# Kernel optimization log

Measured on AMD Instinct MI355X. Metric: run time of the kernel, lower is better.

Reference implementation:

```python
"""Hybrid autoregressive decoder layer with parallel head groups (Hymba-style integration).

Each layer is two adaLN-modulated, post-normalised (DeepNorm) residual sub-layers:
  1) token mixing: one combined input projection whose columns are partitioned among
     head group A = DeepSeek sparse attention (lightning indexer, causal top-k key selection,
        gathered multi-query attention with T5 relative-position bias), and
     head group B = multi-head latent attention (low-rank q and kv, decoupled rotary key);
     group outputs are concatenated over heads and mapped by one output projection;
  2) channel mixing: gated MLP with a causal depthwise width-3 convolution on the gate
     branch between the up-projection and the SiLU.
  x <- LayerNorm(alpha * x + (1 + gate(c)) * sublayer(x * (1 + scale(c)) + shift(c)))
Inputs: x (B,S,D) f32, c (B,D) f32, positions (B,S) int32, per-layer weights stacked on a
leading DEPTH axis, rel_bias (32, A_HEADS) shared by all layers.
Output: (B,S,D).
"""
import math
import jax
import jax.numpy as jnp
from jax import lax
import numpy as np

D_MODEL = 4096
BATCH = 4
SEQ = 2048
DEPTH = 1

A_HEAD_DIM = 128
A_HEADS = D_MODEL // (2 * A_HEAD_DIM)
IDX_HEADS = 32
IDX_HEAD_DIM = 128
IDX_ROPE_DIM = 64
TOPK_MAX = 256
V_HEAD_DIM = 128
B_HEADS = D_MODEL // (2 * V_HEAD_DIM)
Q_LORA_RANK = 1024
KV_LORA_RANK = 512
QK_NOPE_DIM = 128
QK_ROPE_DIM = 64
D_FF = 11008
CONV_WIDTH = 3
REL_BUCKETS = 32
REL_MAX_DIST = 128
ROPE_THETA = 10000.0
Q_BLOCK = 128
LN_EPS = 1e-5
RMS_EPS = 1e-6
NEG_INF = -1e30
DEEPNORM_ALPHA = (2 * DEPTH) ** 0.25
DEEPNORM_BETA = (8 * DEPTH) ** -0.25
MIX_WIDTH = A_HEADS * A_HEAD_DIM + B_HEADS * V_HEAD_DIM
IN_SPLITS = (A_HEADS * A_HEAD_DIM, A_HEAD_DIM, A_HEAD_DIM,
             IDX_HEADS * IDX_HEAD_DIM, IDX_HEAD_DIM, IDX_HEADS,
             Q_LORA_RANK, KV_LORA_RANK, QK_ROPE_DIM)
IN_WIDTH = sum(IN_SPLITS)
SPLIT_POINTS = [int(v) for v in np.cumsum(IN_SPLITS)[:-1]]


def layer_norm(x, g, b):
    xf = x.astype(jnp.float32)
    mu = jnp.mean(xf, axis=-1, keepdims=True)
    var = jnp.mean(jnp.square(xf - mu), axis=-1, keepdims=True)
    y = (xf - mu) * lax.rsqrt(var + LN_EPS)
    return (y * g.astype(jnp.float32) + b.astype(jnp.float32)).astype(x.dtype)


def rms_norm(x, g):
    xf = x.astype(jnp.float32)
    y = xf * lax.rsqrt(jnp.mean(jnp.square(xf), axis=-1, keepdims=True) + RMS_EPS)
    return (y * g.astype(jnp.float32)).astype(x.dtype)


def rope(x, pos):
    half = x.shape[-1] // 2
    freqs = ROPE_THETA ** (-jnp.arange(half, dtype=jnp.float32) / half)
    ang = pos.astype(jnp.float32)[:, :, None] * freqs
    cos = jnp.cos(ang)[:, :, None, :].astype(x.dtype)
    sin = jnp.sin(ang)[:, :, None, :].astype(x.dtype)
    x1, x2 = x[..., :half], x[..., half:]
    return jnp.concatenate([x1 * cos - x2 * sin, x1 * sin + x2 * cos], axis=-1)


def rel_bucket(rel):
    n = jnp.maximum(rel, 0)
    max_exact = REL_BUCKETS // 2
    nf = jnp.maximum(n, 1).astype(jnp.float32)
    large = max_exact + (jnp.log(nf / max_exact) / math.log(REL_MAX_DIST / max_exact)
                         * (REL_BUCKETS - max_exact)).astype(jnp.int32)
    large = jnp.minimum(large, REL_BUCKETS - 1)
    return jnp.where(n < max_exact, n, large)


def dsa_attention(q, k, v, iq, ik, iw, pos, rel_bias):
    B_, S = q.shape[0], q.shape[1]
    topk = min(TOPK_MAX, S // 4)
    nope = IDX_HEAD_DIM - IDX_ROPE_DIM
    iq = jnp.concatenate([iq[..., :nope], rope(iq[..., nope:], pos)], axis=-1)
    ik_h = ik[:, :, None, :]
    ik = jnp.concatenate([ik_h[..., :nope], rope(ik_h[..., nope:], pos)], axis=-1)[:, :, 0, :]
    iw = iw * (IDX_HEADS ** -0.5)
    idx_scale = IDX_HEAD_DIM ** -0.5
    att_scale = A_HEAD_DIM ** -0.5
    key_idx = jnp.arange(S)
    gather = jax.vmap(lambda arr, ii: arr[ii])

    def block(i):
        t0 = i * Q_BLOCK
        qb = lax.dynamic_slice_in_dim(q, t0, Q_BLOCK, axis=1)
        iqb = lax.dynamic_slice_in_dim(iq, t0, Q_BLOCK, axis=1)
        iwb = lax.dynamic_slice_in_dim(iw, t0, Q_BLOCK, axis=1)
        posb = lax.dynamic_slice_in_dim(pos, t0, Q_BLOCK, axis=1)
        tq = t0 + jnp.arange(Q_BLOCK)
        causal = key_idx[None, :] <= tq[:, None]
        dots = jnp.einsum('bthd,bsd->bths', iqb, ik, preferred_element_type=jnp.float32) * idx_scale
        score = jnp.einsum('bths,bth->bts', jax.nn.relu(dots), iwb.astype(jnp.float32))
        score = jnp.where(causal[None], score, NEG_INF)
        _, sel = lax.top_k(score, topk)
        valid = sel <= tq[None, :, None]
        k_sel = gather(k, sel)
        v_sel = gather(v, sel)
        pos_sel = gather(pos, sel)
        bias = rel_bias[rel_bucket(posb[:, :, None] - pos_sel)]
        logits = jnp.einsum('bthd,btkd->bhtk', qb, k_sel, preferred_element_type=jnp.float32) * att_scale
        logits = logits + jnp.transpose(bias, (0, 3, 1, 2)).astype(jnp.float32)
        logits = jnp.where(valid[:, None], logits, NEG_INF)
        p = jax.nn.softmax(logits, axis=-1).astype(v.dtype)
        return jnp.einsum('bhtk,btkd->bthd', p, v_sel)

    out = lax.map(block, jnp.arange(S // Q_BLOCK))
    return jnp.moveaxis(out, 0, 1).reshape(B_, S, A_HEADS * A_HEAD_DIM)


def mla_attention(q_lat, kv_lat, k_rope, pos, q_norm_g, w_uq, kv_norm_g, w_ukv):
    B_, S = q_lat.shape[0], q_lat.shape[1]
    q = (rms_norm(q_lat, q_norm_g) @ w_uq).reshape(B_, S, B_HEADS, QK_NOPE_DIM + QK_ROPE_DIM)
    q = jnp.concatenate([q[..., :QK_NOPE_DIM], rope(q[..., QK_NOPE_DIM:], pos)], axis=-1)
    kv = (rms_norm(kv_lat, kv_norm_g) @ w_ukv).reshape(B_, S, B_HEADS, QK_NOPE_DIM + V_HEAD_DIM)
    k_r = jnp.broadcast_to(rope(k_rope[:, :, None, :], pos), (B_, S, B_HEADS, QK_ROPE_DIM))
    k = jnp.concatenate([kv[..., :QK_NOPE_DIM], k_r], axis=-1)
    v = kv[..., QK_NOPE_DIM:]
    scale = (QK_NOPE_DIM + QK_ROPE_DIM) ** -0.5
    key_idx = jnp.arange(S)

    def block(i):
        t0 = i * Q_BLOCK
        qb = lax.dynamic_slice_in_dim(q, t0, Q_BLOCK, axis=1)
        tq = t0 + jnp.arange(Q_BLOCK)
        logits = jnp.einsum('bthd,bshd->bhts', qb, k, preferred_element_type=jnp.float32) * scale
        logits = jnp.where((key_idx[None, :] <= tq[:, None])[None, None], logits, NEG_INF)
        p = jax.nn.softmax(logits, axis=-1).astype(v.dtype)
        return jnp.einsum('bhts,bshd->bthd', p, v)

    out = lax.map(block, jnp.arange(S // Q_BLOCK))
    return jnp.moveaxis(out, 0, 1).reshape(B_, S, B_HEADS * V_HEAD_DIM)


def causal_dwconv(h, w, b):
    S = h.shape[1]
    hp = jnp.pad(h, ((0, 0), (CONV_WIDTH - 1, 0), (0, 0)))
    out = b
    for j in range(CONV_WIDTH):
        out = out + w[j] * hp[:, j:j + S]
    return out


def conv_glu_ffn(u, w_gate, w_up, conv_w, conv_b, w_down):
    g = causal_dwconv(u @ w_gate, conv_w, conv_b)
    return (jax.nn.silu(g) * (u @ w_up)) @ w_down


def setup_inputs(seed: int = 0) -> dict:
    key = jax.random.key(seed)
    ks = jax.random.split(key, 24)
    f32 = jnp.float32
    L = DEPTH

    def nrm(k, shape, scale):
        return jax.random.normal(k, shape, f32) * scale

    x = nrm(ks[0], (BATCH, SEQ, D_MODEL), 1.0)
    c = nrm(ks[1], (BATCH, D_MODEL), 1.0)
    positions = (jax.random.randint(ks[2], (BATCH, 1), 0, 1024, dtype=jnp.int32)
                 + jnp.arange(SEQ, dtype=jnp.int32)[None, :])
    w_ada = nrm(ks[3], (L, D_MODEL, 6 * D_MODEL), 0.1 * D_MODEL ** -0.5)
    b_ada = nrm(ks[4], (L, 6 * D_MODEL), 0.01)
    col_scale = np.ones((IN_WIDTH,), np.float32)
    v_off = IN_SPLITS[0] + IN_SPLITS[1]
    col_scale[v_off:v_off + A_HEAD_DIM] = DEEPNORM_BETA
    w_in = nrm(ks[5], (L, D_MODEL, IN_WIDTH), D_MODEL ** -0.5) * jnp.asarray(col_scale)
    rel_bias = nrm(ks[6], (REL_BUCKETS, A_HEADS), 0.5)
    q_norm_g = 1.0 + nrm(ks[7], (L, Q_LORA_RANK), 0.02)
    w_uq = nrm(ks[8], (L, Q_LORA_RANK, B_HEADS * (QK_NOPE_DIM + QK_ROPE_DIM)), Q_LORA_RANK ** -0.5)
    kv_norm_g = 1.0 + nrm(ks[9], (L, KV_LORA_RANK), 0.02)
    w_uk = nrm(ks[10], (L, KV_LORA_RANK, B_HEADS, QK_NOPE_DIM), KV_LORA_RANK ** -0.5)
    w_uv = nrm(ks[11], (L, KV_LORA_RANK, B_HEADS, V_HEAD_DIM), DEEPNORM_BETA * KV_LORA_RANK ** -0.5)
    w_ukv = jnp.concatenate([w_uk, w_uv], axis=-1).reshape(L, KV_LORA_RANK, B_HEADS * (QK_NOPE_DIM + V_HEAD_DIM))
    w_o = nrm(ks[12], (L, MIX_WIDTH, D_MODEL), DEEPNORM_BETA * MIX_WIDTH ** -0.5)
    ln1_g = 1.0 + nrm(ks[13], (L, D_MODEL), 0.02)
    ln1_b = nrm(ks[14], (L, D_MODEL), 0.02)
    w_gate = nrm(ks[15], (L, D_MODEL, D_FF), D_MODEL ** -0.5)
    w_up = nrm(ks[16], (L, D_MODEL, D_FF), DEEPNORM_BETA * D_MODEL ** -0.5)
    conv_w = nrm(ks[17], (L, CONV_WIDTH, D_FF), CONV_WIDTH ** -0.5)
    conv_b = nrm(ks[18], (L, D_FF), 0.02)
    w_down = nrm(ks[19], (L, D_FF, D_MODEL), DEEPNORM_BETA * D_FF ** -0.5)
    ln2_g = 1.0 + nrm(ks[20], (L, D_MODEL), 0.02)
    ln2_b = nrm(ks[21], (L, D_MODEL), 0.02)
    return {'x': x, 'c': c, 'positions': positions, 'w_ada': w_ada, 'b_ada': b_ada,
            'w_in': w_in, 'rel_bias': rel_bias, 'q_norm_g': q_norm_g, 'w_uq': w_uq,
            'kv_norm_g': kv_norm_g, 'w_ukv': w_ukv, 'w_o': w_o, 'ln1_g': ln1_g, 'ln1_b': ln1_b,
            'w_gate': w_gate, 'w_up': w_up, 'conv_w': conv_w, 'conv_b': conv_b,
            'w_down': w_down, 'ln2_g': ln2_g, 'ln2_b': ln2_b}


def reference(x, c, positions, w_ada, b_ada, w_in, rel_bias, q_norm_g, w_uq, kv_norm_g, w_ukv,
              w_o, ln1_g, ln1_b, w_gate, w_up, conv_w, conv_b, w_down, ln2_g, ln2_b):
    B_, S = x.shape[0], x.shape[1]
    c_act = jax.nn.silu(c)
    for l in range(DEPTH):
        mod = (c_act @ w_ada[l] + b_ada[l])[:, None, :]
        sh_a, sc_a, g_a, sh_f, sc_f, g_f = jnp.split(mod, 6, axis=-1)
        u = x * (1 + sc_a) + sh_a
        a_q, a_k, a_v, i_q, i_k, i_w, b_ql, b_kvl, b_kr = jnp.split(u @ w_in[l], SPLIT_POINTS, axis=-1)
        y_a = dsa_attention(a_q.reshape(B_, S, A_HEADS, A_HEAD_DIM), a_k, a_v,
                            i_q.reshape(B_, S, IDX_HEADS, IDX_HEAD_DIM), i_k, i_w,
                            positions, rel_bias)
        y_b = mla_attention(b_ql, b_kvl, b_kr, positions, q_norm_g[l], w_uq[l], kv_norm_g[l], w_ukv[l])
        mix = jnp.concatenate([y_a, y_b], axis=-1) @ w_o[l]
        x = layer_norm(DEEPNORM_ALPHA * x + (1 + g_a) * mix, ln1_g[l], ln1_b[l])
        u = x * (1 + sc_f) + sh_f
        y = conv_glu_ffn(u, w_gate[l], w_up[l], conv_w[l], conv_b[l], w_down[l])
        x = layer_norm(DEEPNORM_ALPHA * x + (1 + g_f) * y, ln2_g[l], ln2_b[l])
    return x
```

## Files before the change

kernel.hip:

```cpp
#include <hip/hip_runtime.h>
#include <cstdio>
#include <cstdint>

namespace pg8 {
#define PG8_LAS __attribute__((address_space(3)))
typedef unsigned short bf16_t;
typedef short bf16x8 __attribute__((ext_vector_type(8)));
typedef float f32x4 __attribute__((ext_vector_type(4)));
typedef unsigned u32x4 __attribute__((ext_vector_type(4)));
constexpr int BM = 256, BK = 64, HALF = 128, HTB = HALF * BK * 2  , STAGE_BYTES = 8 * HTB, NXCD = 8, WGM = 8;

__host__ __device__ __forceinline__ int lds_byte(int r, int c) { const int st = (r >> 4) * 2 + (c >> 5), rr = r & 15, cc = c & 31, ob = rr * 64 + cc * 2; return st * 1024 + (ob ^ (((ob >> 9) & 1) << 5)); }
__host__ __device__ __forceinline__ void stage_rc(int b, int& R, int& C) { const int st = b / 1024, sb = b % 1024, swz = sb ^ (((sb >> 9) & 1) << 5); R = (st >> 1) * 16 + swz / 64; C = (st & 1) * 32 + (swz % 64) / 2; }
__host__ __device__ __forceinline__ int perm32(int rho) { const int n = rho >> 4, i = rho & 15; return 8 * (i >> 2) + 4 * n + (i & 3); }

struct Unit { int pm, pn; };
struct Gemm { const bf16_t* A; const bf16_t* Bt; int lda, K; };
typedef int i32x4 __attribute__((ext_vector_type(4)));
typedef int i32x8 __attribute__((ext_vector_type(8)));
__device__ __forceinline__ i32x8 cat8(bf16x8 lo, bf16x8 hi) { return __builtin_shufflevector(__builtin_bit_cast(i32x4, lo), __builtin_bit_cast(i32x4, hi), 0, 1, 2, 3, 4, 5, 6, 7); }

struct StaticOrder {
    int nM, nN, nwg, G, c;
    __host__ __device__ void init(int M, int N, int G_, int c_) { nM = M / BM; nN = N / BM; nwg = nM * nN; G = G_; c = c_; }
    __host__ __device__ bool next(int i, Unit& u) const {
        const long L = (long)i * G + c; if (L >= nwg) return false;
        int wgid = (int)L; { const int q = nwg / NXCD, r = nwg % NXCD, xcd = wgid % NXCD, off = wgid / NXCD; wgid = (xcd < r ? xcd * (q + 1) : r * (q + 1) + (xcd - r) * q) + off; }
        const int nig = WGM * nN, gid = wgid / nig, fm = gid * WGM, gsz = (nM - fm) < WGM ? (nM - fm) : WGM;
        u.pm = fm + ((wgid % nig) % gsz); u.pn = (wgid % nig) / gsz; return true;
    }
    __device__ __forceinline__ void a_ready(const Unit&) const {}
    __device__ __forceinline__ void done(const Unit&) const {}
};

__device__ __forceinline__ unsigned cvt_pk_bf16(float lo, float hi) { unsigned r; asm volatile("v_cvt_pk_bf16_f32 %0, %1, %2" : "=v"(r) : "v"(lo), "v"(hi)); return r; }
__device__ __forceinline__ u32x4 pack8(const f32x4 v0, const f32x4 v1) { u32x4 w; w.x = cvt_pk_bf16(v0[0], v0[1]); w.y = cvt_pk_bf16(v0[2], v0[3]); w.z = cvt_pk_bf16(v1[0], v1[1]); w.w = cvt_pk_bf16(v1[2], v1[3]); return w; }
__device__ __forceinline__ void rope8(f32x4& v0, f32x4& v1, const float* rp) {
    const f32x4 c0 = *(const f32x4*)rp, c1 = *(const f32x4*)(rp + 4);
    float a, b;
    a = v0[0] * c0[0] - v0[1] * c0[1]; b = v0[0] * c0[1] + v0[1] * c0[0]; v0[0] = a; v0[1] = b;
    a = v0[2] * c0[2] - v0[3] * c0[3]; b = v0[2] * c0[3] + v0[3] * c0[2]; v0[2] = a; v0[3] = b;
    a = v1[0] * c1[0] - v1[1] * c1[1]; b = v1[0] * c1[1] + v1[1] * c1[0]; v1[0] = a; v1[1] = b;
    a = v1[2] * c1[2] - v1[3] * c1[3]; b = v1[2] * c1[3] + v1[3] * c1[2]; v1[2] = a; v1[3] = b;
}

struct EpiPlain {
    static constexpr bool PERM = true, AFTER_DRAIN = false;
    bf16_t* O; int ldc;
    __device__ __forceinline__ void operator()(const f32x4 (&acc)[2][2][4][2], const Unit& u, int wr, int wc, int fr, int fq) const {
        const int row0 = u.pm * BM + wr * 64 + fr, col0 = u.pn * BM + wc * 32 + 8 * fq;
#pragma unroll
        for (int ai = 0; ai < 2; ++ai)
#pragma unroll
            for (int m = 0; m < 4; ++m) { bf16_t* rowp = O + (size_t)(row0 + ai * HALF + m * 16) * ldc + col0;
#pragma unroll
                for (int bj = 0; bj < 2; ++bj) *(u32x4*)(rowp + bj * HALF) = pack8(acc[ai][bj][m][0], acc[ai][bj][m][1]); }
    }
};

template <bool F8> struct EpiProj {
    static constexpr bool PERM = true, AFTER_DRAIN = false;
    bf16_t *AQ, *AKV, *IQ, *IKX, *QL, *KVL; float *IW, *RSQQ, *RSQK; const float* ROPE;
    __device__ __forceinline__ void operator()(const f32x4 (&acc)[2][2][4][2], const Unit& u, int wr, int wc, int fr, int fq) const {
        const int pn = F8 ? (u.pn <= 9 ? u.pn : u.pn + 16) : (u.pn < 15 ? u.pn + 10 : 25);
        bf16_t* dst; int pitch, coff, kind = 0; unsigned ropemask = 0u;
        if (pn < 8) { dst = AQ; pitch = 2048; coff = pn * 256; }
        else if (pn == 8) { dst = AKV; pitch = 256; coff = 0; }
        else if (pn < 25) { dst = IQ; pitch = 4096; coff = (pn - 9) * 256; ropemask = 0xAu; }
        else if (pn == 25) { dst = IKX; pitch = 256; coff = 0; ropemask = 0x6u; kind = 3; }
        else if (pn < 30) { dst = QL; pitch = 1024; coff = (pn - 26) * 256; kind = 1; }
        else { dst = KVL; pitch = 512; coff = (pn - 30) * 256; kind = 2; }
        const int row0 = u.pm * BM + wr * 64 + fr, lc0 = wc * 32 + 8 * fq, i0 = 16 * (wc & 1) + 4 * fq;
#pragma unroll
        for (int ai = 0; ai < 2; ++ai)
#pragma unroll
            for (int m = 0; m < 4; ++m) {
                const int row = row0 + ai * HALF + m * 16; float ss = 0.f;
#pragma unroll
                for (int bj = 0; bj < 2; ++bj) {
                    f32x4 v0 = acc[ai][bj][m][0], v1 = acc[ai][bj][m][1];
                    if (F8) { v0 = v0 * (1.0f / 64.0f); v1 = v1 * (1.0f / 64.0f); }
                    if (pn < 8) { v0 = v0 * (0.08838834764831845f * 1.4426950408889634f); v1 = v1 * (0.08838834764831845f * 1.4426950408889634f); }
                    if ((ropemask >> (2 * bj + (wc >> 1))) & 1u) rope8(v0, v1, ROPE + ((size_t)row * 32 + i0) * 2);
                    if (kind == 1 || kind == 2) ss += (v0[0] * v0[0] + v0[1] * v0[1]) + (v0[2] * v0[2] + v0[3] * v0[3]) + (v1[0] * v1[0] + v1[1] * v1[1]) + (v1[2] * v1[2] + v1[3] * v1[3]);
                    if (kind == 3 && bj == 1 && wc == 2) { float* iw = IW + (size_t)row * 32 + 8 * fq; *(f32x4*)iw = v0; *(f32x4*)(iw + 4) = v1; }
                    if (kind == 1 || kind == 2) {
                        int w0 = 0, w1 = 0; w0 = __builtin_amdgcn_cvt_pk_fp8_f32(v0[0], v0[1], w0, false); w0 = __builtin_amdgcn_cvt_pk_fp8_f32(v0[2], v0[3], w0, true);
                        w1 = __builtin_amdgcn_cvt_pk_fp8_f32(v1[0], v1[1], w1, false); w1 = __builtin_amdgcn_cvt_pk_fp8_f32(v1[2], v1[3], w1, true);
                        typedef unsigned u32x2 __attribute__((ext_vector_type(2)));
                        *(u32x2*)((unsigned char*)dst + (size_t)row * pitch + coff + lc0 + bj * HALF) = (u32x2){(unsigned)w0, (unsigned)w1}; }
                    else *(u32x4*)(dst + (size_t)row * pitch + coff + lc0 + bj * HALF) = pack8(v0, v1);
                }
                if (kind == 1 || kind == 2) {
                    ss += __shfl_xor(ss, 16); ss += __shfl_xor(ss, 32);
                    if (fq == 0) { if (kind == 1) RSQQ[(size_t)row * 16 + (pn - 26) * 4 + wc] = ss; else RSQK[(size_t)row * 8 + (pn - 30) * 4 + wc] = ss; }
                }
            }
    }
};

template <bool ISQ> struct EpiUp {
    static constexpr bool PERM = true, AFTER_DRAIN = false;
    bf16_t* O; int ldc; const float* RSQ; const float* ROPE;
    __device__ __forceinline__ void operator()(const f32x4 (&acc)[2][2][4][2], const Unit& u, int wr, int wc, int fr, int fq) const {
        const int row0 = u.pm * BM + wr * 64 + fr, col0 = u.pn * BM + wc * 32 + 8 * fq, i0 = 16 * (wc & 1) + 4 * fq;
#pragma unroll
        for (int ai = 0; ai < 2; ++ai)
#pragma unroll
            for (int m = 0; m < 4; ++m) {
                const int row = row0 + ai * HALF + m * 16; float rs;
                if (ISQ) { const f32x4* p = (const f32x4*)(RSQ + (size_t)row * 16); const f32x4 a = p[0], b = p[1], c = p[2], d = p[3];
                    const float s = ((a[0] + a[1]) + (a[2] + a[3])) + ((b[0] + b[1]) + (b[2] + b[3])) + ((c[0] + c[1]) + (c[2] + c[3])) + ((d[0] + d[1]) + (d[2] + d[3]));
                    rs = (0.07216878364870322f * 1.4426950408889634f / 32.0f) / sqrtf(s * (1.0f / 1024.0f) + 1e-6f); }
                else { const f32x4* p = (const f32x4*)(RSQ + (size_t)row * 8); const f32x4 a = p[0], b = p[1];
                    const float s = ((a[0] + a[1]) + (a[2] + a[3])) + ((b[0] + b[1]) + (b[2] + b[3]));
                    rs = (1.0f / 16.0f) / sqrtf(s * (1.0f / 512.0f) + 1e-6f); }
#pragma unroll
                for (int bj = 0; bj < 2; ++bj) {
                    f32x4 v0 = acc[ai][bj][m][0] * rs, v1 = acc[ai][bj][m][1] * rs;
                    if (ISQ) { if ((4 * u.pn + 2 * bj + (wc >> 1)) % 3 == 2) rope8(v0, v1, ROPE + ((size_t)row * 32 + i0) * 2); }
                    *(u32x4*)(O + (size_t)row * ldc + col0 + bj * HALF) = pack8(v0, v1);
                }
            }
    }
};

struct EpiVT {
    static constexpr bool PERM = true, AFTER_DRAIN = false;
    bf16_t* O; const float* RSQ;
    __device__ __forceinline__ void operator()(const f32x4 (&acc)[2][2][4][2], const Unit& u, int wr, int wc, int fr, int fq) const {
        const int row0 = u.pm * BM + wr * 64 + fr, col0 = u.pn * BM + wc * 32 + 8 * fq;
        f32x4 rs[2][2];
#pragma unroll
        for (int bj = 0; bj < 2; ++bj)
#pragma unroll
            for (int e = 0; e < 8; ++e) { const f32x4* p = (const f32x4*)(RSQ + (size_t)(col0 + bj * HALF + e) * 8); const f32x4 a = p[0], b = p[1];
                const float s = ((a[0] + a[1]) + (a[2] + a[3])) + ((b[0] + b[1]) + (b[2] + b[3]));
                rs[bj][e >> 2][e & 3] = (1.0f / 16.0f) / sqrtf(s * (1.0f / 512.0f) + 1e-6f); }
#pragma unroll
        for (int ai = 0; ai < 2; ++ai)
#pragma unroll
            for (int m = 0; m < 4; ++m) { bf16_t* rowp = O + (size_t)(row0 + ai * HALF + m * 16) * 8192 + col0;
#pragma unroll
                for (int bj = 0; bj < 2; ++bj) *(u32x4*)(rowp + bj * HALF) = pack8(acc[ai][bj][m][0] * rs[bj][0], acc[ai][bj][m][1] * rs[bj][1]); }
    }
};

struct EpiGLU {
    static constexpr bool PERM = true, AFTER_DRAIN = false;
    bf16_t* H; float* GH; float* UPH; const float* cw; const float* cb; PG8_LAS float* halo;
    static __device__ __forceinline__ float shr1(float prev, float cur) { return __builtin_bit_cast(float, __builtin_amdgcn_update_dpp(__builtin_amdgcn_update_dpp(0, __builtin_bit_cast(int, prev), 0x121, 0xf, 0xf, false), __builtin_bit_cast(int, cur), 0x111, 0xf, 0xf, false)); }
    static __device__ __forceinline__ float shr2(float prev, float cur) { return __builtin_bit_cast(float, __builtin_amdgcn_update_dpp(__builtin_amdgcn_update_dpp(0, __builtin_bit_cast(int, prev), 0x122, 0xf, 0xf, false), __builtin_bit_cast(int, cur), 0x112, 0xf, 0xf, false)); }
    __device__ __forceinline__ void operator()(const f32x4 (&acc)[2][2][4][2], const Unit& u, int wr, int wc, int fr, int fq) const {
        constexpr int FFN = 11008;
        const int c0 = u.pn * 128 + wc * 32 + 8 * fq, lc = wc * 32 + 8 * fq;
        float w0[8], w1[8], w2[8], bs[8];
#pragma unroll
        for (int e = 0; e < 8; e += 4) { const f32x4 a = *(const f32x4*)(cw + c0 + e), b = *(const f32x4*)(cw + FFN + c0 + e), d = *(const f32x4*)(cw + 2 * FFN + c0 + e), s = *(const f32x4*)(cb + c0 + e);
#pragma unroll
// ... 179 lines not shown
constexpr int N_PHASES = 11;
#ifndef DSA_NAIVE
#define DSA_NAIVE 0
#endif
#ifndef MK_ONE_LAUNCH
#define MK_ONE_LAUNCH 1
#endif
constexpr float LN_EPS = 1e-5f, ALPHA = 1.189207115002721f;

constexpr size_t MiB = 1u << 20;
constexpr size_t WS_CTL = 0, CTL_ZERO_BYTES = 1 * MiB;
constexpr size_t WS_MOD = 1 * MiB, WS_ROPE = 2 * MiB, WS_RSQQ = 4 * MiB, WS_RSQK = 4 * MiB + 512 * 1024, WS_IW = 5 * MiB, WS_VTA = 6 * MiB, WS_RS1 = 4 * MiB + 768 * 1024  ;
constexpr size_t WS_WIN = 8 * MiB  , WS_WINB = 24 * MiB  , WS_WUQ = 72 * MiB, WS_WUKV = 78 * MiB, WS_WO = 82 * MiB, WS_WGU = 114 * MiB, WS_WD = 286 * MiB;
constexpr size_t WS_U = 372 * MiB, WS_AQ = 436 * MiB, WS_AKV = 468 * MiB, WS_IQ = 472 * MiB, WS_IKX = 536 * MiB, WS_QL = 540 * MiB, WS_KVL = 556 * MiB;
constexpr size_t WS_QB = 564 * MiB, WS_KV = 612 * MiB, WS_KN = 612 * MiB, WS_VT = 644 * MiB, WS_SC = 676 * MiB, WS_MIX = 740 * MiB, WS_Z1 = 804 * MiB, WS_X1 = 932 * MiB;
constexpr size_t WS_GU = 436 * MiB  , WS_GH = 436 * MiB  , WS_UPH = 444 * MiB  , WS_H = 1060 * MiB, WS_U8 = 1232 * MiB  , WS_END = 1264 * MiB;
constexpr int CW_TMO = 0, CW_CODE = 1, CW_BAR = 4096;

constexpr int RING_OFF = 0, RING_BYTES = 131072;
constexpr int LDSCTL_OFF = 135168, MISC_OFF = LDSCTL_OFF + 320;
constexpr int LDS_BYTES = 147456;

#define GAS __attribute__((address_space(1)))
#define LAS __attribute__((address_space(3)))
typedef unsigned short bf16;
typedef unsigned v4u __attribute__((ext_vector_type(4)));
typedef unsigned v2u __attribute__((ext_vector_type(2)));
typedef float f32x4 __attribute__((ext_vector_type(4)));
typedef float f32x2 __attribute__((ext_vector_type(2)));
typedef GAS unsigned gu32;
#define RLX_AGENT __ATOMIC_RELAXED, __HIP_MEMORY_SCOPE_AGENT
// ... 493 lines not shown
    { const float lt = lrun + __shfl_xor(lrun, 32), inv = 16.0f / lt;
      int tq2 = tq; asm volatile("" : "+v"(tq2));
      const unsigned oo = (unsigned)(b * SEQ + tq2) * 4096u + (MODE == 0 ? 2048u + (unsigned)h * 128u : (unsigned)qhead * 128u);
      unsigned char* op = (unsigned char*)MIX + oo;
#pragma unroll
      for (int d = 0; d < 4; ++d)
#pragma unroll
          for (int g = 0; g < 4; ++g) { int wv = 0; wv = __builtin_amdgcn_cvt_pk_fp8_f32(o[d][4 * g] * inv, o[d][4 * g + 1] * inv, wv, false); wv = __builtin_amdgcn_cvt_pk_fp8_f32(o[d][4 * g + 2] * inv, o[d][4 * g + 3] * inv, wv, true);
              *(unsigned*)(op + 32 * d + 8 * g + 4 * hh) = (unsigned)wv; } }
}
#undef ATT_ADVANCE
#undef ATT_TARGET
#undef ATT_POS
}

__device__ __forceinline__ void indexer_unit(Frame& F, int b, int t0) {
    constexpr int KP = 272, KTILE = 64 * KP;
    const int tid = F.tid, lane = F.lane, w = F.wave, l32 = lane & 31, hh = lane >> 5;
    LAS unsigned char* lds = F.lds;
    const bf16* IQ = (const bf16*)(F.ws + WS_IQ); const bf16* IKX = (const bf16*)(F.ws + WS_IKX); const float* IW = (const float*)(F.ws + WS_IW); float* SC = (float*)(F.ws + WS_SC);
    const size_t brow = (size_t)b * SEQ, m0 = brow + t0 + 2 * w;
    att::bf16x8 af[2][8]; float wt[2][16];
#pragma unroll
    for (int tt = 0; tt < 2; ++tt) {
#pragma unroll
        for (int s = 0; s < 8; ++s) af[tt][s] = *(const att::bf16x8*)(IQ + (m0 + tt) * 4096 + l32 * 128 + 16 * s + 8 * hh);
#pragma unroll
        for (int g = 0; g < 4; ++g) { const f32x4 v = *(const f32x4*)(IW + (m0 + tt) * 32 + 8 * g + 4 * hh); wt[tt][4 * g] = v[0]; wt[tt][4 * g + 1] = v[1]; wt[tt][4 * g + 2] = v[2]; wt[tt][4 * g + 3] = v[3]; }
    }
    const int nt = (t0 + 16 + 63) / 64;
// ... 21 lines not shown
                for (int s = 0; s < 8; ++s) acc = __builtin_amdgcn_mfma_f32_32x32x16_bf16(af[tt][s], bfr[s], acc, 0, 0, 0);
                float x = 0.f;
#pragma unroll
                for (int r = 0; r < 16; ++r) x += wt[tt][r] * fmaxf(acc[r], 0.f);
                sc[tt] = x + __shfl_xor(x, 32);
            }
            SC[(m0 + hh) * SEQ + 64 * i + 32 * kb + l32] = hh ? sc[1] : sc[0];
        }
        if (i + 1 < nt) IDX_STORE(i + 1);
        __syncthreads();
    }
#undef IDX_LOAD
#undef IDX_STORE
}
__device__ __forceinline__ void av_transpose(Frame& F, int tile) {
    const bf16* AKV = (const bf16*)(F.ws + WS_AKV); bf16* VTA = (bf16*)(F.ws + WS_VTA);
    LAS unsigned short* T = (LAS unsigned short*)F.lds;
    __syncthreads();
#pragma unroll
    for (int e = 0; e < 2; ++e) { const int tok = F.tid & 63, c = (F.tid >> 6) + 8 * e; const v4u v = *(const v4u*)(AKV + (size_t)(64 * tile + tok) * 256 + 128 + 8 * c);
#pragma unroll
        for (int k = 0; k < 4; ++k) { T[(8 * c + 2 * k) * 72 + tok] = (unsigned short)(v[k] & 0xffffu); T[(8 * c + 2 * k + 1) * 72 + tok] = (unsigned short)(v[k] >> 16); } }
    __syncthreads();
    { const int d = F.tid >> 2, part = F.tid & 3; const LAS v4u* s = (const LAS v4u*)(T + d * 72 + 16 * part);
      v4u* dst = (v4u*)(VTA + (size_t)d * M + 64 * tile + 16 * part); dst[0] = s[0]; dst[1] = s[1]; }
    __syncthreads();
}

struct Args { const float* in[21]; float* out; unsigned char* ws; int ph_lo, ph_hi; };
__global__ void __launch_bounds__(NWAVES * 64, 2) skel_fwd(Args args) {
    extern __shared__ __attribute__((aligned(16))) unsigned char lds[];
    Frame F;
    F.lds = (LAS unsigned char*)lds;
    F.MISC = (volatile LAS unsigned*)(F.lds + MISC_OFF);
    F.tid = threadIdx.x; F.lane = F.tid & 63; F.wave = __builtin_amdgcn_readfirstlane(F.tid >> 6);
    F.G = gridDim.x; { const int bx = blockIdx.x; F.vcu = (F.G % 8 == 0) ? (bx % 8) * (F.G / 8) + bx / 8 : bx; }
    F.ws = args.ws; F.ctl = (gu32*)(args.ws + WS_CTL); F.out = args.out;
#pragma unroll
    for (int i = 0; i < 21; ++i) F.in[i] = args.in[i];
    for (int u = F.tid; u < (LDS_BYTES - LDSCTL_OFF) / 4; u += NWAVES * 64) ((LAS unsigned*)(F.lds + LDSCTL_OFF))[u] = 0u;
    __syncthreads();
    XcdBarrier bar; bar.bar = (unsigned*)(F.ctl + CW_BAR); bar.x = 0; bar.st = nullptr;
    const int lo = args.ph_lo, hi = args.ph_hi;
    if (hi - lo > 1) bar = xcd_barrier_post((unsigned*)(F.ctl + CW_BAR), F.MISC + 8);
#define IN(k) (lo <= (k) && (k) < hi)
#define SEAM(k) do { if (IN(k) && IN((k) + 1)) xcd_barrier(bar); } while (0)
    unsigned char* ws = args.ws;

    if (IN(0)) { p0_prologue(F); SEAM(0); }
    if (IN(1)) { row_pass<1>(F); SEAM(1); }
    if (IN(2)) {
        { pg8::Gemm g{(const bf16*)(ws + WS_U8), (const bf16*)(ws + WS_WIN), D / 2, D / 2}; pg8::StaticOrder S; S.init(M, 4096, F.G, (int)blockIdx.x);
          pg8::EpiProj<true> E{(bf16*)(ws + WS_AQ), (bf16*)(ws + WS_AKV), (bf16*)(ws + WS_IQ), (bf16*)(ws + WS_IKX), (bf16*)(ws + WS_QL), (bf16*)(ws + WS_KVL),
                       (float*)(ws + WS_IW), (float*)(ws + WS_RSQQ), (float*)(ws + WS_RSQK), (const float*)(ws + WS_ROPE)};
          pg8::gemm_phase<pg8::EpiProj<true>, pg8::StaticOrder, true, true, true>(F.lds + RING_OFF, g, S, E); }
        { pg8::Gemm g{(const bf16*)(ws + WS_U), (const bf16*)(ws + WS_WINB), D, D}; pg8::StaticOrder S; S.init(M, 4096, F.G, (int)blockIdx.x);
          pg8::EpiProj<false> E{(bf16*)(ws + WS_AQ), (bf16*)(ws + WS_AKV), (bf16*)(ws + WS_IQ), (bf16*)(ws + WS_IKX), (bf16*)(ws + WS_QL), (bf16*)(ws + WS_KVL),
                       (float*)(ws + WS_IW), (float*)(ws + WS_RSQQ), (float*)(ws + WS_RSQK), (const float*)(ws + WS_ROPE)};
          pg8::gemm_phase<pg8::EpiProj<false>, pg8::StaticOrder, true, true>(F.lds + RING_OFF, g, S, E); }
        SEAM(2);
    }
    if (IN(3)) {
        { pg8::Gemm g{(const bf16*)(ws + WS_QL), (const bf16*)(ws + WS_WUQ), 512, 512}; pg8::StaticOrder S; S.init(M, 3072, F.G, (int)blockIdx.x);
          pg8::EpiUp<true> E{(bf16*)(ws + WS_QB), 3072, (const float*)(ws + WS_RSQQ), (const float*)(ws + WS_ROPE)};
          pg8::gemm_phase<pg8::EpiUp<true>, pg8::StaticOrder, true, true, true>(F.lds + RING_OFF, g, S, E); }
        { pg8::Gemm g{(const bf16*)(ws + WS_KVL), (const bf16*)(ws + WS_WUKV), 256, 256}; pg8::StaticOrder S; S.init(M, 2048, F.G, (int)blockIdx.x);
          pg8::EpiUp<false> E{(bf16*)(ws + WS_KN), 2048, (const float*)(ws + WS_RSQK), nullptr};
          pg8::gemm_phase<pg8::EpiUp<false>, pg8::StaticOrder, true, true, true>(F.lds + RING_OFF, g, S, E); }
        { pg8::Gemm g{(const bf16*)(ws + WS_WUKV) + (size_t)2048 * 256, (const bf16*)(ws + WS_KVL), 256, 256}; pg8::StaticOrder S; S.init(2048, M, F.G, (int)blockIdx.x);
          pg8::EpiVT E{(bf16*)(ws + WS_VT), (const float*)(ws + WS_RSQK)};
          pg8::gemm_phase<pg8::EpiVT, pg8::StaticOrder, true, true, true>(F.lds + RING_OFF, g, S, E); }
        __syncthreads();
        if (blockIdx.x < 128) av_transpose(F, (int)blockIdx.x);
        for (int P = F.vcu; P < 256; P += F.G)     { const int b = P >> 6, j = P & 63; for (int k = 0; k < 2; ++k) indexer_unit(F, b, 16 * (k ? 127 - j : j)); }
        SEAM(3);
    }
    if (IN(4)) {
        for (int P = F.vcu; P < 256; P += F.G)     { const int b = P >> 6, h = (P >> 2) & 15, j = P & 3; for (int k = 0; k < 2; ++k) att::attn_unit<0>(F, b, h, 256 * (k ? 7 - j : j), 0); }
        __syncthreads();
        for (int P = F.vcu; P < 256; P += F.G)     { const int b = P >> 6, j = P & 63;
            __syncthreads();
            for (int k = 0; k < 2; ++k) att::dsa_topk(F, b, 16 * (k ? 127 - j : j), k);
            for (int k = 0; k < 2; ++k) att::attn_unit<1>(F, b, 0, 16 * (k ? 127 - j : j), k); }
        SEAM(4);
    }
    if (IN(5)) {
        pg8::Gemm g{(const bf16*)(ws + WS_MIX), (const bf16*)(ws + WS_WO), D / 2, D / 2};     pg8::StaticOrder S; S.init(M, D, F.G, (int)blockIdx.x);
        pg8::EpiZ<false, 11> E{F.in[I_X], (float*)(ws + WS_Z1), (const float*)(ws + WS_MOD) + 2 * 4096, nullptr, nullptr, nullptr};
        pg8::gemm_phase<pg8::EpiZ<false, 11>, pg8::StaticOrder, true, true, true>(F.lds + RING_OFF, g, S, E);
        SEAM(5);
    }
    if (IN(6)) { row_pass<6>(F); SEAM(6); }
    if (IN(7)) {
        pg8::Gemm g{(const bf16*)(ws + WS_U), (const bf16*)(ws + WS_WGU), D, D}; pg8::StaticOrder S; S.init(M, NGU, F.G, (int)blockIdx.x);
        pg8::EpiGLU E{(bf16*)(ws + WS_H), (float*)(ws + WS_GH), (float*)(ws + WS_UPH), F.in[I_CW], F.in[I_CB], (PG8_LAS float*)(F.lds + RING_BYTES)};
        pg8::gemm_phase<pg8::EpiGLU, pg8::StaticOrder, true, true>(F.lds + RING_OFF, g, S, E);
        SEAM(7);
    }
// ... 37 lines not shown
```

Before: 3.081 ms.

## Switch both attention paths to FP8 operands with scaled MFMA f8f6f4 kernels

Adds an FP8 attention kernel that uses the 32x32x64 f8f6f4 scaled MFMA for QK and PV, and changes the projection and up-projection epilogues to emit FP8 Q, K, V and rope-key buffers with compensating power-of-two scales. The V transpose for head group A now works in bytes, and a separate FP8 rotary-key buffer is added. This halves attention operand bandwidth and LDS traffic and doubles MFMA throughput per instruction. In exchange it loses precision in Q, K, V and the softmax probabilities, and it adds a new scratch region.

Result: faster. 3.020 ms (-2.0%).

```diff
diff --git a/kernel.hip b/kernel.hip
--- a/kernel.hip
+++ b/kernel.hip
@@ -35,6 +35,9 @@
 
 __device__ __forceinline__ unsigned cvt_pk_bf16(float lo, float hi) { unsigned r; asm volatile("v_cvt_pk_bf16_f32 %0, %1, %2" : "=v"(r) : "v"(lo), "v"(hi)); return r; }
 __device__ __forceinline__ u32x4 pack8(const f32x4 v0, const f32x4 v1) { u32x4 w; w.x = cvt_pk_bf16(v0[0], v0[1]); w.y = cvt_pk_bf16(v0[2], v0[3]); w.z = cvt_pk_bf16(v1[0], v1[1]); w.w = cvt_pk_bf16(v1[2], v1[3]); return w; }
+typedef unsigned u32x2 __attribute__((ext_vector_type(2)));
+__device__ __forceinline__ u32x2 pack8f8(const f32x4 v0, const f32x4 v1) { int w0 = 0, w1 = 0; w0 = __builtin_amdgcn_cvt_pk_fp8_f32(v0[0], v0[1], w0, false); w0 = __builtin_amdgcn_cvt_pk_fp8_f32(v0[2], v0[3], w0, true);
+    w1 = __builtin_amdgcn_cvt_pk_fp8_f32(v1[0], v1[1], w1, false); w1 = __builtin_amdgcn_cvt_pk_fp8_f32(v1[2], v1[3], w1, true); return (u32x2){(unsigned)w0, (unsigned)w1}; }
 __device__ __forceinline__ void rope8(f32x4& v0, f32x4& v1, const float* rp) {
     const f32x4 c0 = *(const f32x4*)rp, c1 = *(const f32x4*)(rp + 4);
     float a, b;
@@ -60,7 +63,7 @@
 
 template <bool F8> struct EpiProj {
     static constexpr bool PERM = true, AFTER_DRAIN = false;
-    bf16_t *AQ, *AKV, *IQ, *IKX, *QL, *KVL; float *IW, *RSQQ, *RSQK; const float* ROPE;
+    bf16_t *AQ, *AKV, *IQ, *IKX, *QL, *KVL; float *IW, *RSQQ, *RSQK; const float* ROPE; unsigned char* KR8;
     __device__ __forceinline__ void operator()(const f32x4 (&acc)[2][2][4][2], const Unit& u, int wr, int wc, int fr, int fq) const {
         const int pn = F8 ? (u.pn <= 9 ? u.pn : u.pn + 16) : (u.pn < 15 ? u.pn + 10 : 25);
         bf16_t* dst; int pitch, coff, kind = 0; unsigned ropemask = 0u;
@@ -80,15 +83,13 @@
                 for (int bj = 0; bj < 2; ++bj) {
                     f32x4 v0 = acc[ai][bj][m][0], v1 = acc[ai][bj][m][1];
                     if (F8) { v0 = v0 * (1.0f / 64.0f); v1 = v1 * (1.0f / 64.0f); }
-                    if (pn < 8) { v0 = v0 * (0.08838834764831845f * 1.4426950408889634f); v1 = v1 * (0.08838834764831845f * 1.4426950408889634f); }
+                    if (pn < 8) { v0 = v0 * (8.0f * 0.08838834764831845f * 1.4426950408889634f); v1 = v1 * (8.0f * 0.08838834764831845f * 1.4426950408889634f); }
+                    if (pn == 8 && bj == 0) { v0 = v0 * 0.125f; v1 = v1 * 0.125f; }
                     if ((ropemask >> (2 * bj + (wc >> 1))) & 1u) rope8(v0, v1, ROPE + ((size_t)row * 32 + i0) * 2);
                     if (kind == 1 || kind == 2) ss += (v0[0] * v0[0] + v0[1] * v0[1]) + (v0[2] * v0[2] + v0[3] * v0[3]) + (v1[0] * v1[0] + v1[1] * v1[1]) + (v1[2] * v1[2] + v1[3] * v1[3]);
                     if (kind == 3 && bj == 1 && wc == 2) { float* iw = IW + (size_t)row * 32 + 8 * fq; *(f32x4*)iw = v0; *(f32x4*)(iw + 4) = v1; }
-                    if (kind == 1 || kind == 2) {
-                        int w0 = 0, w1 = 0; w0 = __builtin_amdgcn_cvt_pk_fp8_f32(v0[0], v0[1], w0, false); w0 = __builtin_amdgcn_cvt_pk_fp8_f32(v0[2], v0[3], w0, true);
-                        w1 = __builtin_amdgcn_cvt_pk_fp8_f32(v1[0], v1[1], w1, false); w1 = __builtin_amdgcn_cvt_pk_fp8_f32(v1[2], v1[3], w1, true);
-                        typedef unsigned u32x2 __attribute__((ext_vector_type(2)));
-                        *(u32x2*)((unsigned char*)dst + (size_t)row * pitch + coff + lc0 + bj * HALF) = (u32x2){(unsigned)w0, (unsigned)w1}; }
+                    if (kind == 3 && bj == 1 && wc < 2) *(u32x2*)(KR8 + (size_t)row * 2048 + lc0) = pack8f8(v0 * 0.125f, v1 * 0.125f);
+                    if (kind == 1 || kind == 2 || pn <= 8) *(u32x2*)((unsigned char*)dst + (size_t)row * pitch + coff + lc0 + bj * HALF) = pack8f8(v0, v1);
                     else *(u32x4*)(dst + (size_t)row * pitch + coff + lc0 + bj * HALF) = pack8(v0, v1);
                 }
                 if (kind == 1 || kind == 2) {
@@ -111,15 +112,15 @@
                 const int row = row0 + ai * HALF + m * 16; float rs;
                 if (ISQ) { const f32x4* p = (const f32x4*)(RSQ + (size_t)row * 16); const f32x4 a = p[0], b = p[1], c = p[2], d = p[3];
                     const float s = ((a[0] + a[1]) + (a[2] + a[3])) + ((b[0] + b[1]) + (b[2] + b[3])) + ((c[0] + c[1]) + (c[2] + c[3])) + ((d[0] + d[1]) + (d[2] + d[3]));
-                    rs = (0.07216878364870322f * 1.4426950408889634f / 32.0f) / sqrtf(s * (1.0f / 1024.0f) + 1e-6f); }
+                    rs = (8.0f * 0.07216878364870322f * 1.4426950408889634f / 32.0f) / sqrtf(s * (1.0f / 1024.0f) + 1e-6f); }
                 else { const f32x4* p = (const f32x4*)(RSQ + (size_t)row * 8); const f32x4 a = p[0], b = p[1];
                     const float s = ((a[0] + a[1]) + (a[2] + a[3])) + ((b[0] + b[1]) + (b[2] + b[3]));
-                    rs = (1.0f / 16.0f) / sqrtf(s * (1.0f / 512.0f) + 1e-6f); }
+                    rs = (0.125f / 16.0f) / sqrtf(s * (1.0f / 512.0f) + 1e-6f); }
 #pragma unroll
                 for (int bj = 0; bj < 2; ++bj) {
                     f32x4 v0 = acc[ai][bj][m][0] * rs, v1 = acc[ai][bj][m][1] * rs;
                     if (ISQ) { if ((4 * u.pn + 2 * bj + (wc >> 1)) % 3 == 2) rope8(v0, v1, ROPE + ((size_t)row * 32 + i0) * 2); }
-                    *(u32x4*)(O + (size_t)row * ldc + col0 + bj * HALF) = pack8(v0, v1);
+                    *(u32x2*)((unsigned char*)O + (size_t)row * ldc + col0 + bj * HALF) = pack8f8(v0, v1);
                 }
             }
     }
@@ -140,9 +141,9 @@
 #pragma unroll
         for (int ai = 0; ai < 2; ++ai)
 #pragma unroll
-            for (int m = 0; m < 4; ++m) { bf16_t* rowp = O + (size_t)(row0 + ai * HALF + m * 16) * 8192 + col0;
-#pragma unroll
-                for (int bj = 0; bj < 2; ++bj) *(u32x4*)(rowp + bj * HALF) = pack8(acc[ai][bj][m][0] * rs[bj][0], acc[ai][bj][m][1] * rs[bj][1]); }
+            for (int m = 0; m < 4; ++m) { unsigned char* rowp = (unsigned char*)O + (size_t)(row0 + ai * HALF + m * 16) * 8192 + col0;
+#pragma unroll
+                for (int bj = 0; bj < 2; ++bj) *(u32x2*)(rowp + bj * HALF) = pack8f8(acc[ai][bj][m][0] * rs[bj][0], acc[ai][bj][m][1] * rs[bj][1]); }
     }
 };
 
@@ -352,7 +353,8 @@
 constexpr size_t WS_WIN = 8 * MiB  , WS_WINB = 24 * MiB  , WS_WUQ = 72 * MiB, WS_WUKV = 78 * MiB, WS_WO = 82 * MiB, WS_WGU = 114 * MiB, WS_WD = 286 * MiB;
 constexpr size_t WS_U = 372 * MiB, WS_AQ = 436 * MiB, WS_AKV = 468 * MiB, WS_IQ = 472 * MiB, WS_IKX = 536 * MiB, WS_QL = 540 * MiB, WS_KVL = 556 * MiB;
 constexpr size_t WS_QB = 564 * MiB, WS_KV = 612 * MiB, WS_KN = 612 * MiB, WS_VT = 644 * MiB, WS_SC = 676 * MiB, WS_MIX = 740 * MiB, WS_Z1 = 804 * MiB, WS_X1 = 932 * MiB;
-constexpr size_t WS_GU = 436 * MiB  , WS_GH = 436 * MiB  , WS_UPH = 444 * MiB  , WS_H = 1060 * MiB, WS_U8 = 1232 * MiB  , WS_END = 1264 * MiB;
+constexpr size_t WS_GU = 436 * MiB  , WS_GH = 436 * MiB  , WS_UPH = 444 * MiB  , WS_H = 1060 * MiB, WS_U8 = 1232 * MiB  , WS_KR8 = 1264 * MiB  , WS_END = 1280 * MiB;
+constexpr size_t WS_QB8 = WS_QB, WS_KN8 = WS_KN, WS_VT8 = WS_VT, WS_AQ8 = WS_AQ, WS_AKV8 = WS_AKV, WS_VTA8 = WS_VTA;
 constexpr int CW_TMO = 0, CW_CODE = 1, CW_BAR = 4096;
 
 constexpr int RING_OFF = 0, RING_BYTES = 131072;
@@ -876,6 +878,176 @@
 #undef ATT_POS
 }
 
+namespace att8 {
+typedef float f32x16 __attribute__((ext_vector_type(16)));
+typedef int i32x4 __attribute__((ext_vector_type(4)));
+typedef int i32x8 __attribute__((ext_vector_type(8)));
+constexpr int VP = 80;
+constexpr int BUF = 24576;
+__device__ __forceinline__ int keyperm(int r) { return ((r & 4) << 3) | ((r & 32) >> 1) | ((r & 24) >> 1) | (r & 3); }
+template <int OFF> __device__ __forceinline__ void rd32(i32x4& lo, i32x4& hi, unsigned addr) { asm volatile("ds_read_b128 %0, %2 offset:%3\n\tds_read_b128 %1, %2 offset:%4" : "=&v"(lo), "=&v"(hi) : "v"(addr), "n"(OFF), "n"(OFF + 16)); }
+template <int N> __device__ __forceinline__ void wait32(i32x4& lo, i32x4& hi) { asm volatile("s_waitcnt lgkmcnt(%2)" : "+v"(lo), "+v"(hi) : "n"(N)); }
+__device__ __forceinline__ i32x8 cat(i32x4 lo, i32x4 hi) { return __builtin_shufflevector(lo, hi, 0, 1, 2, 3, 4, 5, 6, 7); }
+__device__ __forceinline__ f32x16 mma(i32x8 a, i32x8 b, f32x16 c) { return __builtin_amdgcn_mfma_scale_f32_32x32x64_f8f6f4(a, b, c, 0, 0, 0, 0, 0, 0); }
+struct Stg {
+    const unsigned char* base; unsigned off[3]; unsigned lds0; int n;
+    template <int E> __device__ __forceinline__ void go() { if (E < n) __builtin_amdgcn_global_load_lds((const unsigned*)(base + off[E]), (LAS unsigned*)(unsigned long long)(lds0 + E * 1024), 16, 0, 0); }
+};
+template <int MODE> __device__ __forceinline__ void attn_unit(Frame& F, int b, int h, int q0, int slot) {
+    constexpr int KD = MODE == 0 ? 192 : 128, KCH = KD / 16, KROWCH = KCH + 1, KP = KROWCH * 16, KS = KD / 64;
+    constexpr int NKI = (64 * KROWCH + 63) / 64;
+    constexpr int VOFF = NKI * 1024;
+    static_assert(64 * KP <= VOFF && VOFF + 10 * 1024 <= BUF && 2 * BUF <= att::X_OFF, "tile buffers");
+    const int tid = F.tid, lane = F.lane, w = F.wave, l32 = lane & 31, hh = lane >> 5;
+    LAS unsigned char* lds = F.lds;
+    unsigned long long wsl_ = (unsigned long long)F.ws; asm volatile("" : "+s"(wsl_)); unsigned char* const WSP = (unsigned char*)wsl_;
+    unsigned long long posl_ = (unsigned long long)F.in[I_POS]; asm volatile("" : "+s"(posl_)); const int* const POSP = (const int*)posl_;
+    const size_t brow = (size_t)b * SEQ;
+    int tq, qhead;
+    if (MODE == 0) { tq = q0 + 32 * w + l32; qhead = h; } else { tq = q0 + 2 * w + (l32 >> 4); qhead = l32 & 15; }
+    const int nt = MODE == 0 ? (q0 + 256) / 64 : (q0 + 16 + 63) / 64;
+    LAS unsigned* bmp = (LAS unsigned*)(lds + att::X_OFF) + slot * 1024;
+    LAS int* posk = (LAS int*)(lds + att::X_OFF + 8192);
+    LAS int* farf = (LAS int*)(lds + att::X_OFF + 8192 + 512);
+    LAS float* rb2 = (LAS float*)(lds + att::X_OFF + 8192 + 1024);
+    int posq = 0, minposq = 0; float bias_far = 0.f;
+    if (MODE == 1) { posq = POSP[brow + tq]; const int p0 = POSP[brow + q0 + 2 * w], p1 = POSP[brow + q0 + 2 * w + 1]; minposq = p0 < p1 ? p0 : p1; }
+    Stg st; st.base = WSP;
+    { int ln_ = lane; asm volatile("" : "+v"(ln_));
+      st.n = NKI + 10 - 3 * w; st.n = st.n < 0 ? 0 : (st.n > 3 ? 3 : st.n);
+#pragma unroll
+      for (int e = 0; e < 3; ++e) { const int I = 3 * w + e;
+          if (I < NKI) { const int q = I * 64 + ln_, rho = q / KROWCH, c = q % KROWCH; const bool ok = rho < 64 && c < KCH; const unsigned kr = (unsigned)keyperm(rho & 63);
+              if (MODE == 0) st.off[e] = !ok ? (unsigned)WS_KN8 : (c < 8 ? (unsigned)WS_KN8 + (unsigned)(brow + kr) * 2048u + (unsigned)h * 128u + 16u * c : (unsigned)WS_KR8 + (unsigned)(brow + kr) * 2048u + 16u * (c - 8));
+              else st.off[e] = !ok ? (unsigned)WS_AKV8 : (unsigned)WS_AKV8 + (unsigned)(brow + kr) * 256u + 16u * c; }
+          else { const int q = (I - NKI) * 64 + ln_, d = q / 5, c = q % 5; const bool ok = d < 128 && c < 4;
+              const unsigned vb = MODE == 0 ? (unsigned)WS_VT8 + (unsigned)(h * 128) * (unsigned)M : (unsigned)WS_VTA8;
+              st.off[e] = !ok ? vb : vb + (unsigned)d * (unsigned)M + (unsigned)brow + 16u * c; } } }
+#define A8_ADVANCE() do { _Pragma("unroll") for (int e = 0; e < 3; ++e) st.off[e] += (3 * w + e < NKI) ? (MODE == 0 ? 64u * 2048u : 64u * 256u) : 64u; } while (0)
+#define A8_TARGET(i_) do { st.lds0 = (unsigned)(unsigned long long)(lds + ((i_) & 1) * BUF) + 3 * w * 1024; } while (0)
+#define A8_POS(i_) do { if (MODE == 1 && tid < 64) { const int* pos_ = POSP + brow + 64 * (i_); const int pk = pos_[tid]; posk[((i_) & 1) * 64 + tid] = pk; int mx = pk; \
+            _Pragma("unroll") for (int o_ = 1; o_ < 64; o_ <<= 1) { const int y = __shfl_xor(mx, o_); mx = mx > y ? mx : y; } \
+            if (tid == 0) farf[(i_) & 1] = mx; } } while (0)
+    f32x16 o[4];
+#pragma unroll
+    for (int d = 0; d < 4; ++d)
+#pragma unroll
+        for (int r = 0; r < 16; ++r) o[d][r] = 0.f;
+    float ninit = 0.f, lrun = 0.f; constexpr float THR = 8.0f;
+    __syncthreads();
+    if (MODE == 1) bias_far = rb2[127 * 16 + qhead];
+    i32x8 qf[KS];
+    { const unsigned char* qp = MODE == 0 ? WSP + WS_QB8 + (brow + tq) * 3072 + qhead * 192 + 32 * hh : WSP + WS_AQ8 + (brow + tq) * 2048 + qhead * 128 + 32 * hh;
+#pragma unroll
+      for (int s = 0; s < KS; ++s) qf[s] = cat(*(const i32x4*)(qp + 64 * s), *(const i32x4*)(qp + 64 * s + 16)); }
+    A8_TARGET(0); st.go<0>(); st.go<1>(); st.go<2>(); A8_POS(0); A8_ADVANCE();
+    asm volatile("s_waitcnt vmcnt(0)" ::: "memory"); __syncthreads();
+    const int tmin = MODE == 0 ? q0 + 32 * w : q0;
+    for (int i = 0; i < nt; ++i) {
+        A8_TARGET(i + 1); if (i + 1 < nt) A8_POS(i + 1);
+        const int key0 = 64 * i;
+        const LAS unsigned char* kbuf = lds + (i & 1) * BUF; const LAS unsigned char* vbuf = kbuf + VOFF;
+        const unsigned kbase = (unsigned)(unsigned long long)(kbuf + l32 * KP + hh * 32), vbase = (unsigned)(unsigned long long)(vbuf + l32 * VP + hh * 32);
+        f32x16 sa[2];
+        float ni_ = ninit; asm volatile("" : "+v"(ni_));
+        if (MODE == 0) {
+#pragma unroll
+            for (int kb = 0; kb < 2; ++kb)
+#pragma unroll
+                for (int r = 0; r < 16; ++r) sa[kb][r] = ni_;
+        } else {
+            const bool far_ = __builtin_amdgcn_readfirstlane(minposq - farf[i & 1]) >= 128;
+#pragma unroll
+            for (int kb = 0; kb < 2; ++kb)
+#pragma unroll
+                for (int g = 0; g < 2; ++g) { float bia[8];
+#pragma unroll
+                    for (int e = 0; e < 8; ++e) bia[e] = bias_far;
+                    if (!far_) { const LAS int* pp = posk + (i & 1) * 64 + 32 * hh + 16 * kb + 8 * g;
+#pragma unroll
+                        for (int e = 0; e < 8; ++e) { int rel = posq - pp[e]; rel = rel < 0 ? 0 : (rel > 127 ? 127 : rel); bia[e] = rb2[rel * 16 + qhead]; } }
+#pragma unroll
+                    for (int e = 0; e < 8; ++e) sa[kb][8 * g + e] = bia[e] + ni_;
+                    __builtin_amdgcn_sched_barrier(0); }
+        }
+        {   i32x4 lo[2], hi[2];
+            rd32<0>(lo[0], hi[0], kbase);
+#pragma unroll
+            for (int n = 0; n < 2 * KS; ++n) { constexpr int dummy = 0; (void)dummy;
+                const int kb = n / KS, s = n % KS;
+                if (n + 1 < 2 * KS) { const int kb1 = (n + 1) / KS, s1 = (n + 1) % KS;
+                    const int offv = 32 * kb1 * KP + 64 * s1;
+                    if (offv == 64) rd32<64>(lo[(n + 1) & 1], hi[(n + 1) & 1], kbase); else if (offv == 128) rd32<128>(lo[(n + 1) & 1], hi[(n + 1) & 1], kbase);
+                    else if (offv == 32 * KP) rd32<32 * KP>(lo[(n + 1) & 1], hi[(n + 1) & 1], kbase); else if (offv == 32 * KP + 64) rd32<32 * KP + 64>(lo[(n + 1) & 1], hi[(n + 1) & 1], kbase);
+                    else rd32<32 * KP + 128>(lo[(n + 1) & 1], hi[(n + 1) & 1], kbase);
+                    wait32<2>(lo[n & 1], hi[n & 1]); }
+                else wait32<0>(lo[n & 1], hi[n & 1]);
+                sa[kb] = mma(cat(lo[n & 1], hi[n & 1]), qf[s], sa[kb]);
+                if (n == 0) { st.go<0>(); st.go<1>(); } if (n == 1) st.go<2>(); }
+        }
+        if (MODE == 0) { if (key0 + 63 > tmin) {
+#pragma unroll
+            for (int kb = 0; kb < 2; ++kb)
+#pragma unroll
+                for (int r = 0; r < 16; ++r) { const int key = key0 + 32 * hh + 16 * kb + r; const float xv = sa[kb][r]; sa[kb][r] = key > tq ? -__builtin_inff() : xv; } } }
+        else { const int wd = (int)bmp[(2 * w + (l32 >> 4)) * 64 + 2 * i + hh];
+#pragma unroll
+            for (int kb = 0; kb < 2; ++kb)
+#pragma unroll
+                for (int r = 0; r < 16; ++r) { const int mk = __builtin_amdgcn_sbfe(wd, 16 * kb + r, 1); const float xv = sa[kb][r];
+                    sa[kb][r] = __builtin_bit_cast(float, (__builtin_bit_cast(int, xv) & mk) | ((int)0xff800000 & ~mk)); } }
+        float mloc = sa[0][0];
+#pragma unroll
+        for (int kb = 0; kb < 2; ++kb)
+#pragma unroll
+            for (int r = 0; r < 16; ++r) mloc = fmaxf(mloc, sa[kb][r]);
+        mloc = fmaxf(mloc, __shfl_xor(mloc, 32));
+        if (i == 0 || __any(mloc > THR)) {
+            const float delta = i == 0 ? (mloc > -1.0e30f ? mloc : 0.f) : fmaxf(mloc, 0.f), alpha = __builtin_amdgcn_exp2f(-delta);
+            ninit -= delta; lrun *= alpha;
+#pragma unroll
+            for (int kb = 0; kb < 2; ++kb)
+#pragma unroll
+                for (int r = 0; r < 16; ++r) sa[kb][r] -= delta;
+#pragma unroll
+            for (int d = 0; d < 4; ++d)
+#pragma unroll
+                for (int r = 0; r < 16; ++r) o[d][r] *= alpha;
+        }
+        float psum = 0.f; i32x8 pf;
+#pragma unroll
+        for (int kb = 0; kb < 2; ++kb)
+#pragma unroll
+            for (int g = 0; g < 4; ++g) { float p[4];
+#pragma unroll
+                for (int e = 0; e < 4; ++e) { p[e] = __builtin_amdgcn_exp2f(sa[kb][4 * g + e]); psum += p[e]; }
+                int wv = 0; wv = __builtin_amdgcn_cvt_pk_fp8_f32(p[0], p[1], wv, false); wv = __builtin_amdgcn_cvt_pk_fp8_f32(p[2], p[3], wv, true); pf[4 * kb + g] = wv; }
+        lrun += psum;
+        {   i32x4 lo[2], hi[2];
+            rd32<0>(lo[0], hi[0], vbase);
+            rd32<32 * VP>(lo[1], hi[1], vbase); wait32<2>(lo[0], hi[0]); o[0] = mma(cat(lo[0], hi[0]), pf, o[0]);
+            rd32<64 * VP>(lo[0], hi[0], vbase); wait32<2>(lo[1], hi[1]); o[1] = mma(cat(lo[1], hi[1]), pf, o[1]);
+            rd32<96 * VP>(lo[1], hi[1], vbase); wait32<2>(lo[0], hi[0]); o[2] = mma(cat(lo[0], hi[0]), pf, o[2]);
+            wait32<0>(lo[1], hi[1]); o[3] = mma(cat(lo[1], hi[1]), pf, o[3]);
+        }
+        A8_ADVANCE();
+        asm volatile("s_waitcnt vmcnt(0)" ::: "memory"); __syncthreads();
+    }
+    { const float lt = lrun + __shfl_xor(lrun, 32), inv = 16.0f / lt;
+      int tq2 = tq; asm volatile("" : "+v"(tq2));
+      const unsigned oo = (unsigned)(b * SEQ + tq2) * 4096u + (MODE == 0 ? 2048u + (unsigned)h * 128u : (unsigned)qhead * 128u);
+      unsigned char* op = WSP + WS_MIX + oo;
+#pragma unroll
+      for (int d = 0; d < 4; ++d)
+#pragma unroll
+          for (int g = 0; g < 4; ++g) { int wv = 0; wv = __builtin_amdgcn_cvt_pk_fp8_f32(o[d][4 * g] * inv, o[d][4 * g + 1] * inv, wv, false); wv = __builtin_amdgcn_cvt_pk_fp8_f32(o[d][4 * g + 2] * inv, o[d][4 * g + 3] * inv, wv, true);
+              *(unsigned*)(op + 32 * d + 8 * g + 4 * hh) = (unsigned)wv; } }
+#undef A8_ADVANCE
+#undef A8_TARGET
+#undef A8_POS
+}
+}
+
 __device__ __forceinline__ void indexer_unit(Frame& F, int b, int t0) {
     constexpr int KP = 272, KTILE = 64 * KP;
     const int tid = F.tid, lane = F.lane, w = F.wave, l32 = lane & 31, hh = lane >> 5;
@@ -927,16 +1099,16 @@
 #undef IDX_STORE
 }
 __device__ __forceinline__ void av_transpose(Frame& F, int tile) {
-    const bf16* AKV = (const bf16*)(F.ws + WS_AKV); bf16* VTA = (bf16*)(F.ws + WS_VTA);
-    LAS unsigned short* T = (LAS unsigned short*)F.lds;
+    const unsigned char* AKV = (const unsigned char*)(F.ws + WS_AKV8); unsigned char* VTA = (unsigned char*)(F.ws + WS_VTA8);
+    LAS unsigned char* T = (LAS unsigned char*)F.lds;
     __syncthreads();
-#pragma unroll
-    for (int e = 0; e < 2; ++e) { const int tok = F.tid & 63, c = (F.tid >> 6) + 8 * e; const v4u v = *(const v4u*)(AKV + (size_t)(64 * tile + tok) * 256 + 128 + 8 * c);
-#pragma unroll
-        for (int k = 0; k < 4; ++k) { T[(8 * c + 2 * k) * 72 + tok] = (unsigned short)(v[k] & 0xffffu); T[(8 * c + 2 * k + 1) * 72 + tok] = (unsigned short)(v[k] >> 16); } }
+    { const int tok = F.tid & 63, c = F.tid >> 6; const v4u v = *(const v4u*)(AKV + (size_t)(64 * tile + tok) * 256 + 128 + 16 * c);
+#pragma unroll
+      for (int k = 0; k < 4; ++k)
+#pragma unroll
+          for (int e = 0; e < 4; ++e) T[(16 * c + 4 * k + e) * 80 + tok] = (unsigned char)(v[k] >> (8 * e)); }
     __syncthreads();
-    { const int d = F.tid >> 2, part = F.tid & 3; const LAS v4u* s = (const LAS v4u*)(T + d * 72 + 16 * part);
-      v4u* dst = (v4u*)(VTA + (size_t)d * M + 64 * tile + 16 * part); dst[0] = s[0]; dst[1] = s[1]; }
+    { const int d = F.tid >> 2, part = F.tid & 3; *(v4u*)(VTA + (size_t)d * M + 64 * tile + 16 * part) = *(const LAS v4u*)(T + d * 80 + 16 * part); }
     __syncthreads();
 }
 
@@ -965,11 +1137,11 @@
     if (IN(2)) {
         { pg8::Gemm g{(const bf16*)(ws + WS_U8), (const bf16*)(ws + WS_WIN), D / 2, D / 2}; pg8::StaticOrder S; S.init(M, 4096, F.G, (int)blockIdx.x);
           pg8::EpiProj<true> E{(bf16*)(ws + WS_AQ), (bf16*)(ws + WS_AKV), (bf16*)(ws + WS_IQ), (bf16*)(ws + WS_IKX), (bf16*)(ws + WS_QL), (bf16*)(ws + WS_KVL),
-                       (float*)(ws + WS_IW), (float*)(ws + WS_RSQQ), (float*)(ws + WS_RSQK), (const float*)(ws + WS_ROPE)};
+                       (float*)(ws + WS_IW), (float*)(ws + WS_RSQQ), (float*)(ws + WS_RSQK), (const float*)(ws + WS_ROPE), ws + WS_KR8};
           pg8::gemm_phase<pg8::EpiProj<true>, pg8::StaticOrder, true, true, true>(F.lds + RING_OFF, g, S, E); }
         { pg8::Gemm g{(const bf16*)(ws + WS_U), (const bf16*)(ws + WS_WINB), D, D}; pg8::StaticOrder S; S.init(M, 4096, F.G, (int)blockIdx.x);
           pg8::EpiProj<false> E{(bf16*)(ws + WS_AQ), (bf16*)(ws + WS_AKV), (bf16*)(ws + WS_IQ), (bf16*)(ws + WS_IKX), (bf16*)(ws + WS_QL), (bf16*)(ws + WS_KVL),
-                       (float*)(ws + WS_IW), (float*)(ws + WS_RSQQ), (float*)(ws + WS_RSQK), (const float*)(ws + WS_ROPE)};
+                       (float*)(ws + WS_IW), (float*)(ws + WS_RSQQ), (float*)(ws + WS_RSQK), (const float*)(ws + WS_ROPE), ws + WS_KR8};
           pg8::gemm_phase<pg8::EpiProj<false>, pg8::StaticOrder, true, true>(F.lds + RING_OFF, g, S, E); }
         SEAM(2);
     }
@@ -989,12 +1161,12 @@
         SEAM(3);
     }
     if (IN(4)) {
-        for (int P = F.vcu; P < 256; P += F.G)     { const int b = P >> 6, h = (P >> 2) & 15, j = P & 3; for (int k = 0; k < 2; ++k) att::attn_unit<0>(F, b, h, 256 * (k ? 7 - j : j), 0); }
+        for (int P = F.vcu; P < 256; P += F.G)     { const int b = P >> 6, h = (P >> 2) & 15, j = P & 3; for (int k = 0; k < 2; ++k) att8::attn_unit<0>(F, b, h, 256 * (k ? 7 - j : j), 0); }
         __syncthreads();
         for (int P = F.vcu; P < 256; P += F.G)     { const int b = P >> 6, j = P & 63;
             __syncthreads();
             for (int k = 0; k < 2; ++k) att::dsa_topk(F, b, 16 * (k ? 127 - j : j), k);
-            for (int k = 0; k < 2; ++k) att::attn_unit<1>(F, b, 0, 16 * (k ? 127 - j : j), k); }
+            for (int k = 0; k < 2; ++k) att8::attn_unit<1>(F, b, 0, 16 * (k ? 127 - j : j), k); }
         SEAM(4);
     }
     if (IN(5)) {
```
